# Performance work log

Hardware: AMD Instinct MI355X
Metric: run time of the kernel (lower is better)

Reference implementation:

```python
import jax, jax.numpy as jnp
from jax import lax
import numpy as np

D_MODEL = 1024
BATCH = 4
SEQ = 4096
DEPTH = 1

N_MEM = 256
EPS = 1e-6
NEG = -1e30
ML_HEADS = 4
ML_DH = 128
ML_WIDTH = ML_HEADS * ML_DH
ML_CHUNK = 64
ML_CONV = 4
NSA_HEADS = 8
NSA_KV = 2
NSA_DH = 64
NSA_WIDTH = NSA_HEADS * NSA_DH
NSA_KV_WIDTH = NSA_KV * NSA_DH
CMP_LEN = 32
CMP_STRIDE = 16
CMP_HIDDEN = 256
SEL_LEN = 64
SEL_TOP = 16
WINDOW = 512
Q_BLOCK = 128
FORCE_BONUS = 1e3
XA_HEADS = 4
XA_DH = 128
XA_WIDTH = XA_HEADS * XA_DH
N_BRANCH = 3
BRANCH_WIDTH = 512
D_FF = 4 * D_MODEL
IN_SPLITS = (ML_WIDTH, ML_WIDTH, ML_WIDTH, ML_WIDTH, ML_HEADS, ML_HEADS,
             NSA_WIDTH, NSA_KV_WIDTH, NSA_KV_WIDTH, NSA_KV_WIDTH, NSA_KV_WIDTH, NSA_KV_WIDTH, NSA_KV_WIDTH,
             3 * NSA_HEADS, XA_WIDTH, N_BRANCH * D_MODEL)
D_IN = 4 * ML_WIDTH + 2 * ML_HEADS + NSA_WIDTH + 6 * NSA_KV_WIDTH + 3 * NSA_HEADS + XA_WIDTH + N_BRANCH * D_MODEL
ML_F_OFF = 4 * ML_WIDTH + ML_HEADS


def rmsnorm(x, g):
    xf = x.astype(jnp.float32)
    y = xf * lax.rsqrt(jnp.mean(xf * xf, axis=-1, keepdims=True) + EPS)
    return (y * g.astype(jnp.float32)).astype(x.dtype)


def alibi_slopes(n):
    return jnp.asarray(2.0 ** (-8.0 * np.arange(1, n + 1) / n), dtype=jnp.float32)


def causal_dwconv(x, w):
    K = w.shape[0]
    T = x.shape[1]
    xp = jnp.pad(x, ((0, 0), (K - 1, 0), (0, 0)))
    y = xp[:, K - 1:K - 1 + T] * w[0]
    for j in range(1, K):
        y = y + xp[:, K - 1 - j:K - 1 - j + T] * w[j]
    return y


def mlstm_chunkwise(q, k, v, i_pre, f_pre):
    f32 = jnp.float32
    B, T, H, Dh = q.shape
    L = ML_CHUNK
    NC = T // L
    def chunks(a):
        return a.astype(f32).reshape(B, NC, L, H, Dh).transpose(0, 3, 1, 2, 4)
    qc, kc, vc = chunks(q), chunks(k) * (Dh ** -0.5), chunks(v)
    li = i_pre.astype(f32).reshape(B, NC, L, H).transpose(0, 3, 1, 2)
    lf = jax.nn.log_sigmoid(f_pre.astype(f32)).reshape(B, NC, L, H).transpose(0, 3, 1, 2)
    b = jnp.cumsum(lf, axis=-1)
    g = b[..., -1]
    causal = np.tril(np.ones((L, L), dtype=bool))
    logD = jnp.where(causal, b[..., :, None] - b[..., None, :] + li[..., None, :], -jnp.inf)
    w_end = g[..., None] - b + li
    m_loc = jnp.max(w_end, axis=-1)
    e = jnp.exp(w_end - m_loc[..., None])
    A = jnp.einsum('bhcs,bhcsk,bhcsv->bhckv', e, kc, vc)
    nA = jnp.einsum('bhcs,bhcsk->bhck', e, kc)

    def step(carry, xs):
        C, n, m = carry
        g_c, m_c, A_c, nA_c = xs
        m_new = jnp.maximum(g_c + m, m_c)
        a = jnp.exp(g_c + m - m_new)
        bb = jnp.exp(m_c - m_new)
        C_new = a[..., None, None] * C + bb[..., None, None] * A_c
        n_new = a[..., None] * n + bb[..., None] * nA_c
        return (C_new, n_new, m_new), (C, n, m)

    init = (jnp.zeros((B, H, Dh, Dh), f32), jnp.zeros((B, H, Dh), f32), jnp.zeros((B, H), f32))
    xs = (jnp.moveaxis(g, 2, 0), jnp.moveaxis(m_loc, 2, 0), jnp.moveaxis(A, 2, 0), jnp.moveaxis(nA, 2, 0))
    _, (C_prev, n_prev, m_prev) = lax.scan(step, init, xs)
    C_prev = jnp.moveaxis(C_prev, 0, 2)
    n_prev = jnp.moveaxis(n_prev, 0, 2)
    m_prev = jnp.moveaxis(m_prev, 0, 2)
    inter_log = b + m_prev[..., None]
    m_t = jnp.maximum(inter_log, jnp.max(logD, axis=-1))
    S = jnp.einsum('bhctd,bhcsd->bhcts', qc, kc) * jnp.exp(logD - m_t[..., None])
    sc = jnp.exp(inter_log - m_t)
    num = jnp.einsum('bhcts,bhcsv->bhctv', S, vc) + sc[..., None] * jnp.einsum('bhctk,bhckv->bhctv', qc, C_prev)
    den = jnp.sum(S, axis=-1) + sc * jnp.einsum('bhctk,bhck->bhct', qc, n_prev)
    h = num / jnp.maximum(jnp.abs(den), jnp.exp(-m_t))[..., None]
    return h.transpose(0, 2, 3, 1, 4).reshape(B, T, H, Dh)


def compress_blocks(kv, pe, w1, w2):
    B, T, G, dh = kv.shape
    nb = (T - CMP_LEN) // CMP_STRIDE + 1
    idx = np.arange(nb)[:, None] * CMP_STRIDE + np.arange(CMP_LEN)[None, :]
    blk = kv[:, idx] + pe[:, None, :]
    blk = blk.transpose(0, 1, 3, 2, 4).reshape(B, nb, G, CMP_LEN * dh)
    return jax.nn.gelu(blk @ w1) @ w2


def nsa_attention(q, kc, vc, ks, vs, kw, vw, gates):
    f32 = jnp.float32
    B, T, H, dh = q.shape
    G = kc.shape[2]
    R = H // G
    nbc = kc.shape[1]
    nbs = T // SEL_LEN
    topn = min(SEL_TOP, nbs)
    scale = dh ** -0.5
    slopes = alibi_slopes(H).reshape(G, R)
    cmp_end = jnp.asarray(np.arange(nbc) * CMP_STRIDE + CMP_LEN - 1, jnp.int32)
    cs = np.arange(nbc) * CMP_STRIDE
    js = np.arange(nbs) * SEL_LEN
    overlap = jnp.asarray(((cs[:, None] < js[None, :] + SEL_LEN) & (cs[:, None] + CMP_LEN > js[None, :])).astype(np.float32))
    qg = q.astype(f32).reshape(B, T, G, R, dh)
    gg = gates.astype(f32).reshape(B, T, G, R, 3)
    kc = kc.astype(f32)
    vc = vc.astype(f32)
    ks_blk = ks.astype(f32).reshape(B, nbs, SEL_LEN, G, dh).transpose(0, 3, 1, 2, 4)
    vs_blk = vs.astype(f32).reshape(B, nbs, SEL_LEN, G, dh).transpose(0, 3, 1, 2, 4)
    kw_pad = jnp.pad(kw.astype(f32), ((0, 0), (WINDOW, 0), (0, 0), (0, 0)))
    vw_pad = jnp.pad(vw.astype(f32), ((0, 0), (WINDOW, 0), (0, 0), (0, 0)))
    b_ix = jnp.arange(B)[:, None, None, None]
    g_ix = jnp.arange(G)[None, None, :, None]
    blk_ids = jnp.arange(nbs)

    def one_block(c):
        t0 = c * Q_BLOCK
        qb = lax.dynamic_slice_in_dim(qg, t0, Q_BLOCK, axis=1) * scale
        gb = lax.dynamic_slice_in_dim(gg, t0, Q_BLOCK, axis=1)
        tpos = t0 + jnp.arange(Q_BLOCK)
        dist_c = tpos[:, None] - cmp_end[None, :]
        s_c = jnp.einsum('bqgrd,bngd->bqgrn', qb, kc) - slopes[:, :, None] * dist_c[:, None, None, :]
        ok_c = (dist_c >= 0)[:, None, None, :]
        p_c = jax.nn.softmax(jnp.where(ok_c, s_c, NEG), axis=-1) * ok_c
        o_c = jnp.einsum('bqgrn,bngd->bqgrd', p_c, vc)
        imp = jnp.einsum('bqgrn,nj->bqgj', p_c, overlap)
        cur = tpos // SEL_LEN
        sel_ok = (blk_ids[None, :] <= cur[:, None])[:, None, :]
        forced = ((blk_ids[None, :] == 0) | (blk_ids[None, :] == cur[:, None]) | (blk_ids[None, :] == cur[:, None] - 1))[:, None, :]
        score = jnp.where(sel_ok, imp + jnp.where(forced, FORCE_BONUS, 0.0), NEG)
        _, idx = lax.top_k(score, topn)
        k_sel = ks_blk[b_ix, g_ix, idx].reshape(B, Q_BLOCK, G, topn * SEL_LEN, dh)
        v_sel = vs_blk[b_ix, g_ix, idx].reshape(B, Q_BLOCK, G, topn * SEL_LEN, dh)
        kpos = (idx[..., None] * SEL_LEN + jnp.arange(SEL_LEN)).reshape(B, Q_BLOCK, G, topn * SEL_LEN)
        dist_s = tpos[None, :, None, None] - kpos
        s_s = jnp.einsum('bqgrd,bqgkd->bqgrk', qb, k_sel) - slopes[None, None, :, :, None] * dist_s[:, :, :, None, :]
        ok_s = (dist_s >= 0)[:, :, :, None, :]
        p_s = jax.nn.softmax(jnp.where(ok_s, s_s, NEG), axis=-1)
        o_s = jnp.einsum('bqgrk,bqgkd->bqgrd', p_s, v_sel)
        k_win = lax.dynamic_slice_in_dim(kw_pad, t0, Q_BLOCK + WINDOW, axis=1)
        v_win = lax.dynamic_slice_in_dim(vw_pad, t0, Q_BLOCK + WINDOW, axis=1)
        wpos = t0 - WINDOW + jnp.arange(Q_BLOCK + WINDOW)
        dist_w = tpos[:, None] - wpos[None, :]
        ok_w = ((dist_w >= 0) & (dist_w < WINDOW) & (wpos[None, :] >= 0))[:, None, None, :]
        s_w = jnp.einsum('bqgrd,bkgd->bqgrk', qb, k_win) - slopes[:, :, None] * dist_w[:, None, None, :]
        p_w = jax.nn.softmax(jnp.where(ok_w, s_w, NEG), axis=-1)
        o_w = jnp.einsum('bqgrk,bkgd->bqgrd', p_w, v_win)
        return gb[..., 0:1] * o_c + gb[..., 1:2] * o_s + gb[..., 2:3] * o_w

    out = lax.map(one_block, jnp.arange(T // Q_BLOCK))
    return jnp.moveaxis(out, 0, 1).reshape(B, T, H * dh)


def memory_cross_attention(q, mem_n, w_mem_kv):
    f32 = jnp.float32
    B, T, _ = q.shape
    M = mem_n.shape[1]
    kv = mem_n @ w_mem_kv
    mk, mv = jnp.split(kv, 2, axis=-1)
    qh = q.astype(f32).reshape(B, T, XA_HEADS, XA_DH) * (XA_DH ** -0.5)
    mk = mk.astype(f32).reshape(B, M, XA_HEADS, XA_DH)
    mv = mv.astype(f32).reshape(B, M, XA_HEADS, XA_DH)
    p = jax.nn.softmax(jnp.einsum('bthd,bmhd->bhtm', qh, mk), axis=-1)
    return jnp.einsum('bhtm,bmhd->bthd', p, mv).reshape(B, T, XA_WIDTH)


def hybrid_layer(h, mem, g_mix, w_in, b_in, ml_conv, ml_norm_g, cmp_pe, cmp_w1, cmp_w2,
                 g_mem, w_mem_kv, w_branch, w_out, g_ffn, w_ff1, w_ff2):
    f32 = jnp.float32
    B, T, _ = h.shape
    dt = h.dtype
    u = rmsnorm(h, g_mix)
    proj = u @ w_in + b_in
    splits = [int(s) for s in np.cumsum(IN_SPLITS)[:-1]]
    (ml_q, ml_k, ml_v, ml_o, ml_i, ml_f, ns_q, ns_kc, ns_vc, ns_ks, ns_vs, ns_kw, ns_vw,
     ns_g, xa_q, mg) = jnp.split(proj, splits, axis=-1)
    qk = jax.nn.silu(causal_dwconv(jnp.concatenate([ml_q, ml_k], axis=-1), ml_conv))
    mq, mk = jnp.split(qk, 2, axis=-1)
    hml = mlstm_chunkwise(mq.reshape(B, T, ML_HEADS, ML_DH), mk.reshape(B, T, ML_HEADS, ML_DH),
                          ml_v.reshape(B, T, ML_HEADS, ML_DH), ml_i, ml_f)
    hml = (hml * lax.rsqrt(jnp.mean(hml * hml, axis=-1, keepdims=True) + EPS)).reshape(B, T, ML_WIDTH)
    y_ml = (jax.nn.sigmoid(ml_o.astype(f32)) * hml * ml_norm_g.astype(f32)).astype(dt)
    kc = compress_blocks(ns_kc.reshape(B, T, NSA_KV, NSA_DH), cmp_pe[0], cmp_w1[0], cmp_w2[0])
    vc = compress_blocks(ns_vc.reshape(B, T, NSA_KV, NSA_DH), cmp_pe[1], cmp_w1[1], cmp_w2[1])
    y_nsa = nsa_attention(ns_q.reshape(B, T, NSA_HEADS, NSA_DH), kc, vc,
                          ns_ks.reshape(B, T, NSA_KV, NSA_DH), ns_vs.reshape(B, T, NSA_KV, NSA_DH),
                          ns_kw.reshape(B, T, NSA_KV, NSA_DH), ns_vw.reshape(B, T, NSA_KV, NSA_DH),
                          jax.nn.sigmoid(ns_g)).astype(dt)
    y_xa = memory_cross_attention(xa_q, rmsnorm(mem, g_mem), w_mem_kv).astype(dt)
    ys = jnp.stack([y_ml, y_nsa, y_xa], axis=2)
    ups = jnp.einsum('btjc,jcd->btjd', ys, w_branch)
    gates = jax.nn.sigmoid(mg.reshape(B, T, N_BRANCH, D_MODEL))
    merged = jnp.sum(gates * ups, axis=2)
    h = h + merged @ w_out
    a = rmsnorm(h, g_ffn) @ w_ff1
    return h + jnp.square(jax.nn.relu(a)) @ w_ff2


def setup_inputs(seed: int = 0) -> dict:
    key = jax.random.key(seed)
# ... rest of the reference not shown
```

## Files before the change

### kernel.hip

```cpp
#include <hip/hip_runtime.h>
#include <hip/hip_cooperative_groups.h>
#include <cstdio>
namespace cg = cooperative_groups;
#include <stdint.h>

typedef unsigned short bf16_t;
__device__ __forceinline__ float bf2f(bf16_t v) { return __uint_as_float(((unsigned)v) << 16); }
__device__ __forceinline__ bf16_t f2bf(float f) { unsigned u = __float_as_uint(f); return (bf16_t)((u + 0x7fffu + ((u >> 16) & 1u)) >> 16); }

constexpr int NB = 4, T = 4096, M = NB * T, D = 1024, DIN = 6944, FF = 4096;
constexpr float EPS = 1e-6f;
constexpr int C_MLI = 2048, C_NSG = 3336, C_MG = 3872;
constexpr int P_MLQ = 0, P_MLK = 512, P_MLV = 1024, P_MLO = 1536, P_NSQ = 2048, P_KC = 2560, P_VC = 2688, P_KS = 2816, P_VS = 2944, P_KW = 3072, P_VW = 3200, P_XAQ = 3328, PW = 3840;
constexpr size_t MiB = 1u << 20;
constexpr size_t WS_U = 40 * MiB;
constexpr size_t WS_P = 72 * MiB;
constexpr size_t WS_Y = 200 * MiB;
constexpr size_t WS_S32 = 248 * MiB;
constexpr size_t WS_MEMKV = 250 * MiB;
constexpr size_t WS_KC = 252 * MiB;
constexpr size_t WS_VC = 252 * MiB + 512 * 1024;
constexpr size_t WS_NA = 253 * MiB;
constexpr size_t WS_G = 253 * MiB + 512 * 1024;
constexpr size_t WS_MLOC = 253 * MiB + 512 * 1024 + 4096;
// ... 591 lines not shown
    const float scale2 = 0.08838834764831845f * nsa::LOG2E;
    float mx = -INFINITY, l = 0.f; f32x4 o[8];
#pragma unroll
    for (int db = 0; db < 8; ++db) o[db] = (f32x4){0.f, 0.f, 0.f, 0.f};
    __syncthreads();
#pragma unroll 1
    for (int tile = 0; tile < 4; ++tile) {
        const NLAS char* Kb = lds + l_k(tile); const NLAS char* Vb = lds + l_v(tile);
        f32x4 s[4];
        { bf16x8 a[4][4];
#pragma unroll
          for (int kb = 0; kb < 4; ++kb)
#pragma unroll
              for (int ks = 0; ks < 4; ++ks) a[kb][ks] = *(const NLAS bf16x8*)(Kb + (kb * 16 + i) * RS + 16 * g + 64 * ks);
#pragma unroll
          for (int kb = 0; kb < 4; ++kb) s[kb] = mfma16(a[kb][0], qf[0], (f32x4){0.f, 0.f, 0.f, 0.f});
#pragma unroll
          for (int ks = 1; ks < 4; ++ks)
#pragma unroll
              for (int kb = 0; kb < 4; ++kb) s[kb] = mfma16(a[kb][ks], qf[ks], s[kb]); }
        float mt = -INFINITY;
#pragma unroll
        for (int kb = 0; kb < 4; ++kb)
#pragma unroll
            for (int r = 0; r < 4; ++r) { const float v = s[kb][r] * scale2; s[kb][r] = v; mt = fmaxf(mt, v); }
        mt = fmaxf(mt, __shfl_xor(mt, 16)); mt = fmaxf(mt, __shfl_xor(mt, 32));
        const float mn = fmaxf(mx, mt), alpha = __builtin_amdgcn_exp2f(mx - mn); float sum = 0.f;
#pragma unroll
        for (int kb = 0; kb < 4; ++kb)
#pragma unroll
            for (int r = 0; r < 4; ++r) { const float p = __builtin_amdgcn_exp2f(s[kb][r] - mn); s[kb][r] = p; sum += p; }
        l = l * alpha + sum; mx = mn;
#pragma unroll
        for (int db = 0; db < 8; ++db) o[db] = o[db] * alpha;
        const NLAS char* vb = Vb + (4 * g + (i >> 2)) * RS + (i & 3) * 8;
#pragma unroll
        for (int kk = 0; kk < 2; ++kk) {
            u32x4 pw; pw.x = pkbf(s[2 * kk][0], s[2 * kk][1]); pw.y = pkbf(s[2 * kk][2], s[2 * kk][3]); pw.z = pkbf(s[2 * kk + 1][0], s[2 * kk + 1][1]); pw.w = pkbf(s[2 * kk + 1][2], s[2 * kk + 1][3]);
            const bf16x8 pf = __builtin_bit_cast(bf16x8, pw);
            s16x4 lo[8], hi[8];
#pragma unroll
            for (int db = 0; db < 8; ++db) { const NLAS char* vp = vb + (2 * kk) * 16 * RS + db * 32; lo[db] = vtr(vp); hi[db] = vtr(vp + 16 * RS); }
#pragma unroll
            for (int db = 0; db < 8; ++db) o[db] = mfma16((bf16x8){lo[db][0], lo[db][1], lo[db][2], lo[db][3], hi[db][0], hi[db][1], hi[db][2], hi[db][3]}, pf, o[db]);
        }
    }
    l += __shfl_xor(l, 16); l += __shfl_xor(l, 32);
    const float inv = 1.f / l;
    bf16_t* yo = Yxa + m * 512 + h * 128 + 4 * g;
#pragma unroll
    for (int db = 0; db < 8; ++db) { u32x2 v; v.x = pkbf(o[db][0] * inv, o[db][1] * inv); v.y = pkbf(o[db][2] * inv, o[db][3] * inv); *(u32x2*)(yo + db * 16) = v; }
    __syncthreads();
}
__device__ __forceinline__ void memkv_tile(const bf16_t* MEMN, const bf16_t* Wmkv, bf16_t* MEMKV, int tile) {
    const int tid = threadIdx.x, lane = tid & 63, w = __builtin_amdgcn_readfirstlane(tid >> 6), i = lane & 15, g = lane >> 4;
    const int r0 = (tile >> 4) * 64 + (w >> 1) * 16, c0 = (tile & 15) * 64 + (w & 1) * 32;
    const bf16_t* ap = MEMN + (size_t)(r0 + i) * 1024 + 8 * g; const bf16_t* bp = Wmkv + (size_t)(c0 + i) * 1024 + 8 * g;
    f32x4 acc0 = (f32x4){0.f, 0.f, 0.f, 0.f}, acc1 = acc0;
#pragma unroll 1
    for (int k0 = 0; k0 < 32; k0 += 8) { bf16x8 a[8], b0[8], b1[8];
#pragma unroll
        for (int kk = 0; kk < 8; ++kk) { a[kk] = *(const bf16x8*)(ap + 32 * (k0 + kk)); b0[kk] = *(const bf16x8*)(bp + 32 * (k0 + kk)); b1[kk] = *(const bf16x8*)(bp + 16 * 1024 + 32 * (k0 + kk)); }
#pragma unroll
        for (int kk = 0; kk < 8; ++kk) { acc0 = mfma16(a[kk], b0[kk], acc0); acc1 = mfma16(a[kk], b1[kk], acc1); } }
#pragma unroll
    for (int r = 0; r < 4; ++r) { bf16_t* o = MEMKV + (size_t)(r0 + 4 * g + r) * 1024 + c0 + i; o[0] = f2bf(acc0[r]); o[16] = f2bf(acc1[r]); }
}
__device__ __forceinline__ void phase(NLAS char* lds, const bf16_t* P, const bf16_t* MEMKV, bf16_t* Yxa) {
#pragma unroll 1
    for (int u = blockIdx.x; u < 512; u += gridDim.x) unit(lds, P, MEMKV, Yxa, u >> 7, (u >> 5) & 3, u & 31);
}
}

namespace ml {
using nsa::bf16x8; using nsa::s16x4; using nsa::f32x4; using nsa::u32x4; using nsa::u32x2; using nsa::vtr; using nsa::mfma16; using nsa::pkbf;
constexpr int RS = 272, TB = 64 * RS, RSS = 144;
constexpr float KSCALE = 0.08838834764831845f;
__device__ __forceinline__ float scan_add(float v, int lane) {
#pragma unroll
    for (int o = 1; o < 64; o <<= 1) { const float u = __shfl_up(v, o); if (lane >= o) v += u; }
    return v; }
__device__ __forceinline__ float scan_max(float v, int lane) {
#pragma unroll
    for (int o = 1; o < 64; o <<= 1) { const float u = __shfl_up(v, o); if (lane >= o) v = fmaxf(v, u); }
    return v; }
__device__ __forceinline__ bf16x8 trpair(const NLAS char* p, int hi_off) { const s16x4 lo = vtr(p), hi = vtr(p + hi_off); return (bf16x8){lo[0], lo[1], lo[2], lo[3], hi[0], hi[1], hi[2], hi[3]}; }
__device__ __forceinline__ void load_conv(NLAS char* dst, const bf16_t* P, const float* cw, int colP, int cwc, size_t m0, int tseq0, int tid) {
    const int s = tid >> 3, c16 = (tid & 7) * 16;
    u32x4 raw[2][4]; f32x4 wv[2][4][2];
#pragma unroll
    for (int half = 0; half < 2; ++half) { const int c = c16 + half * 8;
#pragma unroll
        for (int j = 0; j < 4; ++j) { const bool ok = (tseq0 + s - j >= 0); const size_t row = m0 + s - (ok ? j : 0);
            raw[half][j] = *(const u32x4*)(P + row * PW + colP + c);
            const f32x4 w0 = *(const f32x4*)(cw + j * 1024 + cwc + c), w1 = *(const f32x4*)(cw + j * 1024 + cwc + c + 4); const f32x4 z = (f32x4){0.f, 0.f, 0.f, 0.f};
            wv[half][j][0] = ok ? w0 : z; wv[half][j][1] = ok ? w1 : z; } }
#pragma unroll
    for (int half = 0; half < 2; ++half) { const int c = c16 + half * 8; float acc[8];
#pragma unroll
        for (int e = 0; e < 8; ++e) acc[e] = 0.f;
#pragma unroll
        for (int j = 0; j < 4; ++j) { const u32x4 r4 = raw[half][j]; const f32x4 w0 = wv[half][j][0], w1 = wv[half][j][1];
            acc[0] += w0[0] * pg8::bflo(r4.x); acc[1] += w0[1] * pg8::bfhi(r4.x); acc[2] += w0[2] * pg8::bflo(r4.y); acc[3] += w0[3] * pg8::bfhi(r4.y);
            acc[4] += w1[0] * pg8::bflo(r4.z); acc[5] += w1[1] * pg8::bfhi(r4.z); acc[6] += w1[2] * pg8::bflo(r4.w); acc[7] += w1[3] * pg8::bfhi(r4.w); }
#pragma unroll
        for (int e = 0; e < 8; ++e) acc[e] = acc[e] * __builtin_amdgcn_rcpf(1.f + __expf(-acc[e]));
        u32x4 o; o.x = pkbf(acc[0], acc[1]); o.y = pkbf(acc[2], acc[3]); o.z = pkbf(acc[4], acc[5]); o.w = pkbf(acc[6], acc[7]);
        *(NLAS u32x4*)(dst + s * RS + c * 2) = o; }
}
struct RawT { u32x4 v[3]; };
__device__ __forceinline__ void raw_issue(RawT& r, const bf16_t* P, int colP, size_t m0, int tseq0, int tid) {
#pragma unroll
    for (int it = 0; it < 3; ++it) { int idx = tid + 512 * it; idx = idx < 1072 ? idx : 1071; const int row = idx >> 4, c = (idx & 15) * 8; const bool ok = (tseq0 + row - 3 >= 0);
        const u32x4 v = *(const u32x4*)(P + (ok ? m0 + row - 3 : m0) * PW + colP + c); r.v[it] = ok ? v : (u32x4){0u, 0u, 0u, 0u}; }
}
__device__ __forceinline__ void raw_store(NLAS char* dst, const RawT& r, int tid) {
#pragma unroll
    for (int it = 0; it < 3; ++it) { int idx = tid + 512 * it; idx = idx < 1072 ? idx : 1071; *(NLAS u32x4*)(dst + (idx >> 4) * RS + (idx & 15) * 16) = r.v[it]; }
}
// ... 105 lines not shown
      const NLAS f32x4* np = (const NLAS f32x4*)(nprev + part * 16); const f32x4 n0 = np[0], n1 = np[1], n2 = np[2], n3 = np[3];
      float a = pg8::bflo(q0.x) * n0[0] + pg8::bfhi(q0.x) * n0[1] + pg8::bflo(q0.y) * n0[2] + pg8::bfhi(q0.y) * n0[3] + pg8::bflo(q0.z) * n1[0] + pg8::bfhi(q0.z) * n1[1] + pg8::bflo(q0.w) * n1[2] + pg8::bfhi(q0.w) * n1[3]
              + pg8::bflo(q1.x) * n2[0] + pg8::bfhi(q1.x) * n2[1] + pg8::bflo(q1.y) * n2[2] + pg8::bfhi(q1.y) * n2[3] + pg8::bflo(q1.z) * n3[0] + pg8::bfhi(q1.z) * n3[1] + pg8::bflo(q1.w) * n3[2] + pg8::bfhi(q1.w) * n3[3];
      a += __shfl_xor(a, 1); a += __shfl_xor(a, 2); a += __shfl_xor(a, 4); if (part == 0) qn[tq] = a; }
    const int tb = w >> 1;
    {
        float rs[4] = {0.f, 0.f, 0.f, 0.f};
#pragma unroll
        for (int sbi = 0; sbi < 2; ++sbi) { const int sb = 2 * (w & 1) + sbi; f32x4 acc = (f32x4){0.f, 0.f, 0.f, 0.f};
            if (sb <= tb) {
#pragma unroll
                for (int ks = 0; ks < 4; ++ks) acc = mfma16(*(const NLAS bf16x8*)(lds + L_Q + (tb * 16 + i) * RS + (32 * ks + 8 * g) * 2), *(const NLAS bf16x8*)(lds + L_K + (sb * 16 + i) * RS + (32 * ks + 8 * g) * 2), acc); }
            const int sx = sb * 16 + i; const float cf = colf[sx];
#pragma unroll
            for (int r = 0; r < 4; ++r) { const int t = tb * 16 + 4 * g + r; const float v = (sx <= t) ? acc[r] * KSCALE * __expf(rowf[t] + cf) : 0.f; rs[r] += v;
                *(NLAS bf16_t*)(lds + L_S + t * RSS + sx * 2) = f2bf(v); } }
#pragma unroll
        for (int r = 0; r < 4; ++r) { float x = rs[r]; x += __shfl_xor(x, 1); x += __shfl_xor(x, 2); x += __shfl_xor(x, 4); x += __shfl_xor(x, 8); if (i == 0) denp[(w & 1) * 64 + tb * 16 + 4 * g + r] = x; }
    }
    __syncthreads();
    f32x4 a1[4], a2[4];
#pragma unroll
    for (int vb = 0; vb < 4; ++vb) { a1[vb] = (f32x4){0.f, 0.f, 0.f, 0.f}; a2[vb] = (f32x4){0.f, 0.f, 0.f, 0.f}; }
    const int vb0 = (w & 1) * 4, troff = (8 * g + (i >> 2)) * RS + (i & 3) * 8;
#pragma unroll
    for (int kk = 0; kk < 2; ++kk) { if (32 * kk <= tb * 16 + 15) { const bf16x8 sf = *(const NLAS bf16x8*)(lds + L_S + (tb * 16 + i) * RSS + (32 * kk + 8 * g) * 2);
#pragma unroll
        for (int vb = 0; vb < 4; ++vb) a1[vb] = mfma16(sf, trpair(lds + L_V + kk * 32 * RS + troff + (vb0 + vb) * 32, 4 * RS), a1[vb]); } }
#pragma unroll
    for (int ks = 0; ks < 4; ++ks) { const bf16x8 qf = *(const NLAS bf16x8*)(lds + L_Q + (tb * 16 + i) * RS + (32 * ks + 8 * g) * 2);
#pragma unroll
        for (int vb = 0; vb < 4; ++vb) a2[vb] = mfma16(qf, trpair(lds + L_C + ks * 32 * RS + troff + (vb0 + vb) * 32, 4 * RS), a2[vb]); }
    float hv[4][4], sq[4] = {0.f, 0.f, 0.f, 0.f};
#pragma unroll
    for (int r = 0; r < 4; ++r) { const int t = tb * 16 + 4 * g + r; const float sc = scv[t]; const float den = denp[t] + denp[64 + t] + sc * qn[t]; const float hd = 1.f / fmaxf(fabsf(den), emt[t]);
#pragma unroll
        for (int vb = 0; vb < 4; ++vb) { const float x = (a1[vb][r] + sc * a2[vb][r]) * hd; hv[vb][r] = x; sq[r] += x * x; } }
#pragma unroll
    for (int r = 0; r < 4; ++r) { float x = sq[r]; x += __shfl_xor(x, 1); x += __shfl_xor(x, 2); x += __shfl_xor(x, 4); x += __shfl_xor(x, 8); if (i == 0) ssq[(w & 1) * 64 + tb * 16 + 4 * g + r] = x; }
    __syncthreads();
#pragma unroll
    for (int r = 0; r < 4; ++r) { const int t = tb * 16 + 4 * g + r; const float rinv = rsqrtf((ssq[t] + ssq[64 + t]) * (1.f / 128.f) + EPS);
#pragma unroll
        for (int vb = 0; vb < 4; ++vb) { const int v = (vb0 + vb) * 16 + i; const float o = bf2f(*(const NLAS bf16_t*)(lds + L_RQ + t * RS + v * 2));
            *(NLAS bf16_t*)(lds + L_RK + t * RS + v * 2) = f2bf(__builtin_amdgcn_rcpf(1.f + __expf(-o)) * hv[vb][r] * rinv * ng[vb]); } }
    __syncthreads();
    { bf16_t* yp = Yml + (m0 + srow) * 512 + h * 128 + c16; *(u32x4*)yp = *(const NLAS u32x4*)(lds + L_RK + srow * RS + c16 * 2); *(u32x4*)(yp + 8) = *(const NLAS u32x4*)(lds + L_RK + srow * RS + c16 * 2 + 16); }
    __syncthreads();
}
}

namespace cmpr {
using nsa::bf16x8; using nsa::f32x4; using nsa::u32x4; using nsa::mfma16; using nsa::pkbf;
constexpr int RSX = 144, L_X = 0, L_PE = 272 * RSX  , L_H = L_PE + 8192, RSH = 528;
__device__ __forceinline__ void unit(NLAS char* lds, const bf16_t* P, const float* pe, const bf16_t* W1t, const bf16_t* W2t, bf16_t* KC, bf16_t* VC, int u) {
    const int tid = threadIdx.x, lane = tid & 63, w = __builtin_amdgcn_readfirstlane(tid >> 6), i = lane & 15, g = lane >> 4;
    const int nt = u & 15, gq = (u >> 4) & 1, b = (u >> 5) & 3, kv = u >> 7;
    const int pcol = (kv ? P_VC : P_KC) + gq * 64, tok0 = 256 * nt;
    for (int ch = tid; ch < 272 * 8; ch += 512) { const int row = ch >> 3, c8 = (ch & 7) * 8, tok = tok0 + row;
        u32x4 v = (u32x4){0u, 0u, 0u, 0u}; if (tok < T) v = *(const u32x4*)(P + ((size_t)b * T + tok) * PW + pcol + c8);
        *(NLAS u32x4*)(lds + L_X + row * RSX + c8 * 2) = v; }
    for (int e = tid; e < 2048; e += 512) ((NLAS float*)(lds + L_PE))[e] = pe[kv * 2048 + e];
    __syncthreads();
    f32x4 acc[2]; acc[0] = (f32x4){0.f, 0.f, 0.f, 0.f}; acc[1] = acc[0];
    const bf16_t* wb = W1t + ((size_t)kv * 256 + 32 * w + i) * 2048 + 8 * g;
#define CMPR_LOAD(dst, k0_) { _Pragma("unroll") for (int kk = 0; kk < 8; ++kk) { dst[kk][0] = *(const bf16x8*)(wb + 32 * ((k0_) + kk)); dst[kk][1] = *(const bf16x8*)(wb + 16 * 2048 + 32 * ((k0_) + kk)); } }
#define CMPR_COMP(src, k0_) { _Pragma("unroll") for (int kk = 0; kk < 8; ++kk) { const int ks = (k0_) + kk, l = ks >> 1, dh = ks & 1; \
            const u32x4 raw = *(const NLAS u32x4*)(lds + L_X + (16 * i + l) * RSX + dh * 64 + 16 * g); \
            const NLAS float* pp = (const NLAS float*)(lds + L_PE) + l * 64 + dh * 32 + 8 * g; const f32x4 p0 = *(const NLAS f32x4*)pp, p1 = *(const NLAS f32x4*)(pp + 4); \
            u32x4 a; a.x = pkbf(pg8::bflo(raw.x) + p0[0], pg8::bfhi(raw.x) + p0[1]); a.y = pkbf(pg8::bflo(raw.y) + p0[2], pg8::bfhi(raw.y) + p0[3]); \
            a.z = pkbf(pg8::bflo(raw.z) + p1[0], pg8::bfhi(raw.z) + p1[1]); a.w = pkbf(pg8::bflo(raw.w) + p1[2], pg8::bfhi(raw.w) + p1[3]); \
            const bf16x8 af = __builtin_bit_cast(bf16x8, a); \
            acc[0] = mfma16(af, src[kk][0], acc[0]); acc[1] = mfma16(af, src[kk][1], acc[1]); } }
    { bf16x8 bA[8][2], bB[8][2];
      CMPR_LOAD(bA, 0)
#pragma unroll 1
      for (int k0 = 0; k0 < 64; k0 += 16) { CMPR_LOAD(bB, k0 + 8) CMPR_COMP(bA, k0) if (k0 + 16 < 64) CMPR_LOAD(bA, k0 + 16) CMPR_COMP(bB, k0 + 8) } }
#undef CMPR_LOAD
#undef CMPR_COMP
#pragma unroll
    for (int cb = 0; cb < 2; ++cb)
#pragma unroll
        for (int r = 0; r < 4; ++r) { const float x = acc[cb][r], uu = 0.7978845608028654f * (x + 0.044715f * x * x * x); const float gl = x * __builtin_amdgcn_rcpf(1.f + __expf(-2.f * uu));
            *(NLAS bf16_t*)(lds + L_H + (4 * g + r) * RSH + (32 * w + cb * 16 + i) * 2) = f2bf(gl); }
    __syncthreads();
    if (w < 4) { f32x4 o = (f32x4){0.f, 0.f, 0.f, 0.f}; const bf16_t* w2 = W2t + ((size_t)kv * 64 + 16 * w + i) * 256 + 8 * g;
#pragma unroll
        for (int ks = 0; ks < 8; ++ks) o = mfma16(*(const NLAS bf16x8*)(lds + L_H + i * RSH + (32 * ks + 8 * g) * 2), *(const bf16x8*)(w2 + 32 * ks), o);
        bf16_t* dst = (kv ? VC : KC);
#pragma unroll
        for (int r = 0; r < 4; ++r) dst[((size_t)(b * 256 + 16 * nt + 4 * g + r) * 2 + gq) * 64 + 16 * w + i] = f2bf(o[r]); }
    __syncthreads();
}
}

#define LAS __attribute__((address_space(3)))
constexpr int NTHREADS = 512, LDS_BYTES = 147456;
constexpr size_t WS_WIN = 1 * MiB, WS_WG = 9 * MiB, WS_WBR = 15 * MiB, WS_WOUT = 18 * MiB, WS_WFF1 = 20 * MiB, WS_WFF2 = 28 * MiB, WS_WMKV = 36 * MiB, WS_WC1 = 38 * MiB;
constexpr size_t WS_BIASP = 253 * MiB + 768 * 1024, WS_XCH = 254 * MiB;
#define XB_TMO      128
#define XB_XCNT(j)  (256  + 64 * (j))
#define XB_XSUB(j)  (1280 + 64 * (j))
#define XB_XGEN(j)  (2304 + 64 * (j))
#define XB_TOP      3328
#define XB_TOPGEN   3392
#define XCD_BAR_WORDS 3456
#define XB_SPIN_CAP (1u << 18)

__device__ __forceinline__ unsigned xb_ld(unsigned* p)              { return __hip_atomic_load(p, __ATOMIC_RELAXED, __HIP_MEMORY_SCOPE_AGENT); }
__device__ __forceinline__ unsigned xb_add(unsigned* p, unsigned v) { return __hip_atomic_fetch_add(p, v, __ATOMIC_RELAXED, __HIP_MEMORY_SCOPE_AGENT); }
__device__ __forceinline__ unsigned xb_xcc_id() { return (unsigned)__builtin_amdgcn_s_getreg((3 << 11) | 20) & 0xFu; }
#define XB_SPIN(cond, bar) do { unsigned _sp = 0; while (cond) { __builtin_amdgcn_s_sleep(1); \
    if ((++_sp & 255u) == 0u) { if (xb_ld(&(bar)[XB_TMO])) break; if (_sp > XB_SPIN_CAP) { atomicAdd(&(bar)[XB_TMO], 1u); break; } } } } while (0)

struct XcdBarrier {
    unsigned* bar; unsigned x;
    volatile LAS unsigned* st;
};

__device__ __forceinline__ XcdBarrier xcd_barrier_post(unsigned* bar, volatile LAS unsigned* st) {
    XcdBarrier b; b.bar = bar; b.x = xb_xcc_id(); b.st = st;
    if (threadIdx.x == 0) (void)xb_add(&bar[XB_XCNT(b.x)], 1u);
    return b;
}
__device__ __forceinline__ void xcd_barrier_complete(unsigned* bar, unsigned x, unsigned& nloc, unsigned& nx) {
    const unsigned G = gridDim.x * gridDim.y * gridDim.z;
    unsigned sum, cnt, mine, sp = 0u;
    for (;;) {
        sum = 0u; cnt = 0u; mine = 0u;
#pragma unroll
        for (unsigned j = 0; j < 16; ++j) { const unsigned c = xb_ld(&bar[XB_XCNT(j)]); sum += c; cnt += (c > 0u) ? 1u : 0u; mine = (j == x) ? c : mine; }
        if (sum == G) break;
// ... 86 lines not shown
    float* NA = (float*)(ws + WS_NA); float* Gc = (float*)(ws + WS_G); float* Mloc = (float*)(ws + WS_MLOC); float* Mprev = (float*)(ws + WS_MPREV);
    bf16_t* Abuf = (bf16_t*)out;
    bf16_t* GATES = P; bf16_t* MERGED = U; bf16_t* AFFN = U; bf16_t* HBUF = P;
    bf16_t* Wi = (bf16_t*)(ws + WS_WIN); bf16_t* Wg = (bf16_t*)(ws + WS_WG); bf16_t* Wbr = (bf16_t*)(ws + WS_WBR); bf16_t* Wo = (bf16_t*)(ws + WS_WOUT);
    bf16_t* Wf1 = (bf16_t*)(ws + WS_WFF1); bf16_t* Wf2 = (bf16_t*)(ws + WS_WFF2); bf16_t* Wmkv = (bf16_t*)(ws + WS_WMKV);
    float* biasP = (float*)(ws + WS_BIASP); bf16_t* Wc1 = (bf16_t*)(ws + WS_WC1); bf16_t* Wc2 = (bf16_t*)(ws + WS_BIASP + 65536);
    const int tid = threadIdx.x, lane = tid & 63, wave = __builtin_amdgcn_readfirstlane(tid >> 6);
    const int G = gridDim.x, bid = blockIdx.x;
    const int lo = a.ph_lo, hi = a.ph_hi;
    volatile LAS unsigned* xbst = (volatile LAS unsigned*)(lds3 + LDS_BYTES - 64);
    if (tid < 2) xbst[tid] = 0u;
    __syncthreads();
    const XcdBarrier bar = xcd_barrier_post((unsigned*)ws, xbst);
    if (tid == 0) __hip_atomic_store((unsigned*)ws + 12544 + bid, xb_xcc_id() + 1u, __ATOMIC_RELAXED, __HIP_MEMORY_SCOPE_AGENT);
#define PHASE(k) if (lo <= (k) && (k) < hi)
#define SEAM(k) if (lo <= (k) && (k) + 1 < hi) xcd_barrier(bar)
    PHASE(0) {
        LAS float* scr = (LAS float*)(lds3 + wave * 16384);
        const int gw = bid * 8 + wave, NGW = G * 8;
        constexpr int I0 = 16 * 64, I1 = 16 * 40, I2 = 16 * 16, I3 = 16 * 96, I4 = 8 * 32, I5 = 16 * 32, I6 = 16 * 128, I7 = 64 * 32, I8 = 16 * 32;
        constexpr int I9 = 32 * 8, I10 = 4 * 2;
        constexpr int NITEMS = I0 + I1 + I2 + I3 + 3 * I4 + I5 + I6 + I7 + I8 + 2 * I9 + 2 * I10;
        for (int it = gw; it < NITEMS; it += NGW) {
            int r = it;
            if (r < I0) { tr_item(w_in, DIN, 2048, 1024, Wi, 0, scr, r, lane); continue; } r -= I0;
            if (r < I1) { tr_item(w_in + 2056, DIN, 1280, 1024, Wi, 2048, scr, r, lane); continue; } r -= I1;
            if (r < I2) { tr_item(w_in + 3360, DIN, 512, 1024, Wi, 3328, scr, r, lane); continue; } r -= I2;
            if (r < I3) { tr_item(w_in + C_MG, DIN, 3072, 1024, Wg, 0, scr, r, lane); continue; } r -= I3;
            if (r < 3 * I4) { const int j = r / I4; tr_item(w_branch + (size_t)j * 512 * 1024, 1024, 1024, 512, Wbr + (size_t)j * 1024 * 512, 0, scr, r % I4, lane); continue; } r -= 3 * I4;
            if (r < I5) { tr_item(w_out, 1024, 1024, 1024, Wo, 0, scr, r, lane); continue; } r -= I5;
            if (r < I6) { tr_item(w_ff1, FF, FF, 1024, Wf1, 0, scr, r, lane); continue; } r -= I6;
            if (r < I7) { tr_item(w_ff2, 1024, 1024, FF, Wf2, 0, scr, r, lane); continue; } r -= I7;
            if (r < I8) { tr_item(w_mem_kv, 1024, 1024, 1024, Wmkv, 0, scr, r, lane); continue; } r -= I8;
            if (r < 2 * I9) { const int kv = r / I9; tr_item(cmp_w1 + (size_t)kv * 2048 * 256, 256, 256, 2048, Wc1 + (size_t)kv * 256 * 2048, 0, scr, r % I9, lane); continue; } r -= 2 * I9;
            { const int kv = r / I10; tr_item(cmp_w2 + (size_t)kv * 256 * 64, 64, 64, 256, Wc2 + (size_t)kv * 64 * 256, 0, scr, r % I10, lane); }
        }
        for (int i = bid * NTHREADS + tid; i < 256 * 1024; i += G * NTHREADS) { const int r = i >> 10, k = i & 1023; bf16_t v = 0;
            if (r < 32) v = f2bf(w_in[(size_t)k * DIN + small_src_col(r)]);
            else if (r >= 128 && r < 160) { const float w = w_in[(size_t)k * DIN + small_src_col(r - 128)]; v = f2bf(w - bf2f(f2bf(w))); }
            Wi[(size_t)(3840 + r) * 1024 + k] = v; }
        for (int c = bid * NTHREADS + tid; c < 4096; c += G * NTHREADS) { float v = 0.f;
            if (c < 2048) v = b_in[c]; else if (c < 3328) v = b_in[c + 8]; else if (c < 3840) v = b_in[c + 32]; else if (c < 3872) v = b_in[small_src_col(c - 3840)];
            biasP[c] = v; }
        for (int m = gw; m < M; m += NGW) rms_row_wave(x + (size_t)m * D, g_mix, U + (size_t)m * D, lane);
        for (int m = gw; m < 1024; m += NGW) rms_row_wave(mem + (size_t)m * D, g_mem, MEMN + (size_t)m * D, lane);
    }
    SEAM(0);
    PHASE(1) {
        { pg8::Gemm g{U, Wi, M, 4096, D}; pg8::StaticOrder S; S.init(M, 4096, G, bid);
          pg8::EpiStore<0> E{P, biasP, S32, PW, 15};
          pg8::gemm_phase<pg8::EpiStore<0>, pg8::StaticOrder, true, true>(lds3, g, S, E); }
    }
    SEAM(1);
    PHASE(2) { for (int tl_ = bid; tl_ < 256; tl_ += G) xa::memkv_tile(MEMN, Wmkv, MEMKV, tl_);
               for (int ci = bid; ci < 1024; ci += G) ml::m1_unit((NLAS char*)lds_raw, P, ml_conv, S32, Abuf, NA, Gc, Mloc, ci);
               for (int u = bid; u < 256; u += G) cmpr::unit((NLAS char*)lds_raw, P, cmp_pe, Wc1, Wc2, KC, VC, u);
    }
    SEAM(2);
    PHASE(3) { unsigned* m2cnt = (unsigned*)ws + 12288;
               ml::m2_items(Abuf, NA, Gc, Mloc, Mprev);
               asm volatile("s_waitcnt vmcnt(0)" ::: "memory"); __syncthreads();
               if (tid == 0) { __builtin_amdgcn_fence(__ATOMIC_RELEASE, "agent"); asm volatile("s_waitcnt vmcnt(0)" ::: "memory"); __hip_atomic_fetch_add(m2cnt, 1u, __ATOMIC_RELAXED, __HIP_MEMORY_SCOPE_AGENT); }
               nsa::phase((NLAS char*)lds_raw, P, S32, KC, VC, Ynsa);
               xa::phase((NLAS char*)lds_raw, P, MEMKV, Yxa);
               if (tid == 0) { unsigned sp = 0; while (__hip_atomic_load(m2cnt, __ATOMIC_RELAXED, __HIP_MEMORY_SCOPE_AGENT) < (unsigned)G) { __builtin_amdgcn_s_sleep(2); if (++sp > (1u << 22)) break; }
                               __builtin_amdgcn_fence(__ATOMIC_ACQUIRE, "agent"); asm volatile("s_waitcnt vmcnt(0)" ::: "memory"); }
               __syncthreads();
               for (int ci = bid; ci < 1024; ci += G) ml::m3_unit((NLAS char*)lds_raw, P, ml_conv, S32, Abuf, NA, Mprev, ml_norm_g, Yml, ci); }
    SEAM(4);
    unsigned* gcnt = (unsigned*)ws + 13312 + 16 * (bid & 63);
    bool panel_sync = false;
    if (G == 256) { volatile LAS unsigned* flag = (volatile LAS unsigned*)(lds3 + LDS_BYTES - 48);
        if (wave == 0) { const unsigned* xt = (const unsigned*)ws + 12544; unsigned x0 = 0, same = 1;
            for (int k = 0; k < 4; ++k) { const unsigned xv = __hip_atomic_load(xt + lane + 64 * k, __ATOMIC_RELAXED, __HIP_MEMORY_SCOPE_AGENT); if (k == 0) x0 = xv; same &= (xv == x0 && xv != 0u) ? 1u : 0u; }
            const unsigned long long all = __ballot(same != 0u); if (lane == 0) flag[0] = (all == ~0ull) ? 1u : 0u; }
        __syncthreads();
        panel_sync = flag[0] != 0u; }
    const bool light = true;
#define PSEAM(k, n) if (lo <= (k) && (k) + 1 < hi) { if (panel_sync) group_barrier(gcnt, 4u * (n), light); else xcd_barrier(bar); }
    PHASE(5) { pg8::Gemm g{U, Wg, M, 3072, D}; pg8::StaticOrder S; S.init(M, 3072, G, bid);
               pg8::EpiStore<1> E{GATES, b_in + C_MG, nullptr, 4096, -1};
               pg8::gemm_phase<pg8::EpiStore<1>, pg8::StaticOrder, true, true>(lds3, g, S, E); }
    PSEAM(5, 1);
    PHASE(6) { pg8::Gemm g{Yml, Wbr, M, 1024, 512}; pg8::MergeOrder S; S.so.init(M, 1024, G, bid); S.sa = (size_t)M * 512 * 2; S.sb = (size_t)1024 * 512 * 2;
               pg8::EpiMergeG E{GATES, (bf16_t*)out, MERGED};
               pg8::gemm_phase<pg8::EpiMergeG, pg8::MergeOrder, true, true>(lds3, g, S, E); }
    PSEAM(6, 2);
    PHASE(7) { pg8::Gemm g{MERGED, Wo, M, 1024, D}; pg8::StaticOrder S; S.init(M, 1024, G, bid);
               pg8::EpiResRms E{x, out, nullptr, AFFN, g_ffn, (float*)(ws + WS_XCH), (unsigned*)ws + 4096};
               pg8::gemm_phase<pg8::EpiResRms, pg8::StaticOrder, false, true>(lds3, g, S, E); }
    PSEAM(7, 3);
    PHASE(9) { pg8::Gemm g{AFFN, Wf1, M, FF, D}; pg8::StaticOrder S; S.init(M, FF, G, bid);
               pg8::EpiStore<2> E{HBUF, nullptr, nullptr, FF, -1};
               pg8::gemm_phase<pg8::EpiStore<2>, pg8::StaticOrder, true, true>(lds3, g, S, E); }
    PSEAM(9, 4);
    PHASE(10) { pg8::Gemm g{HBUF, Wf2, M, 1024, FF}; pg8::StaticOrder S; S.init(M, 1024, G, bid);
                pg8::EpiResRms E{out, nullptr, out, nullptr, g_final, (float*)(ws + WS_XCH + 262144), (unsigned*)ws + 4096 + 4096};
                pg8::gemm_phase<pg8::EpiResRms, pg8::StaticOrder, false, true>(lds3, g, S, E); }
}
constexpr int N_PHASES = 12;
extern "C" void kernel_launch(void* const* d_in, const int* in_sizes, int n_in, void* d_out, int out_size, void* d_ws, size_t ws_size, hipStream_t stream) {
    static int grid = 0;
    if (grid == 0) {
        int dev = 0, cus = 0, per_cu = 0;
        (void)hipGetDevice(&dev); (void)hipDeviceGetAttribute(&cus, hipDeviceAttributeMultiprocessorCount, dev);
        (void)hipFuncSetAttribute((const void*)mega, hipFuncAttributeMaxDynamicSharedMemorySize, LDS_BYTES);
        (void)hipOccupancyMaxActiveBlocksPerMultiprocessor(&per_cu, (const void*)mega, NTHREADS, LDS_BYTES);
// ... 16 lines not shown
```

Before: 1.000 ms.

## Stage memkv and compression GEMM operands through double-buffered LDS

The memory-KV projection tile and the compression MLP first layer previously had each wave read its operand fragments directly from global memory. Both now load cooperative tiles into double-buffered LDS, with register prefetch of the next K chunks, and waves read MFMA fragments from shared memory. In the compression unit, the positional-embedding add is also moved into the one-time activation staging pass instead of being redone per fragment. This aims to cut redundant global loads and improve coalescing, at the cost of more barriers and LDS traffic per K step.

```diff
diff --git a/kernel.hip b/kernel.hip
--- a/kernel.hip
+++ b/kernel.hip
@@ -667,19 +667,34 @@
     for (int db = 0; db < 8; ++db) { u32x2 v; v.x = pkbf(o[db][0] * inv, o[db][1] * inv); v.y = pkbf(o[db][2] * inv, o[db][3] * inv); *(u32x2*)(yo + db * 16) = v; }
     __syncthreads();
 }
-__device__ __forceinline__ void memkv_tile(const bf16_t* MEMN, const bf16_t* Wmkv, bf16_t* MEMKV, int tile) {
+__device__ __forceinline__ void memkv_tile(NLAS char* lds, const bf16_t* MEMN, const bf16_t* Wmkv, bf16_t* MEMKV, int tile) {
+    constexpr int RSK = 528, TBK = 64 * RSK;
     const int tid = threadIdx.x, lane = tid & 63, w = __builtin_amdgcn_readfirstlane(tid >> 6), i = lane & 15, g = lane >> 4;
-    const int r0 = (tile >> 4) * 64 + (w >> 1) * 16, c0 = (tile & 15) * 64 + (w & 1) * 32;
-    const bf16_t* ap = MEMN + (size_t)(r0 + i) * 1024 + 8 * g; const bf16_t* bp = Wmkv + (size_t)(c0 + i) * 1024 + 8 * g;
+    const int r0 = (tile >> 4) * 64, c0 = (tile & 15) * 64;
+    const bf16_t* ap = MEMN + (size_t)(r0 + (tid >> 5)) * 1024 + (tid & 31) * 8; const bf16_t* bp = Wmkv + (size_t)(c0 + (tid >> 5)) * 1024 + (tid & 31) * 8;
+    const int soff = (tid >> 5) * RSK + (tid & 31) * 16;
+    u32x4 ra[4], rb[4];
+#define MKV_LOAD(kc) { _Pragma("unroll") for (int q = 0; q < 4; ++q) { ra[q] = *(const u32x4*)(ap + (size_t)q * 16 * 1024 + (kc) * 256); rb[q] = *(const u32x4*)(bp + (size_t)q * 16 * 1024 + (kc) * 256); } }
+#define MKV_STORE(buf) { _Pragma("unroll") for (int q = 0; q < 4; ++q) { *(NLAS u32x4*)(lds + (buf) * 2 * TBK + soff + q * 16 * RSK) = ra[q]; *(NLAS u32x4*)(lds + (buf) * 2 * TBK + TBK + soff + q * 16 * RSK) = rb[q]; } }
     f32x4 acc0 = (f32x4){0.f, 0.f, 0.f, 0.f}, acc1 = acc0;
-#pragma unroll 1
-    for (int k0 = 0; k0 < 32; k0 += 8) { bf16x8 a[8], b0[8], b1[8];
-#pragma unroll
-        for (int kk = 0; kk < 8; ++kk) { a[kk] = *(const bf16x8*)(ap + 32 * (k0 + kk)); b0[kk] = *(const bf16x8*)(bp + 32 * (k0 + kk)); b1[kk] = *(const bf16x8*)(bp + 16 * 1024 + 32 * (k0 + kk)); }
-#pragma unroll
-        for (int kk = 0; kk < 8; ++kk) { acc0 = mfma16(a[kk], b0[kk], acc0); acc1 = mfma16(a[kk], b1[kk], acc1); } }
-#pragma unroll
-    for (int r = 0; r < 4; ++r) { bf16_t* o = MEMKV + (size_t)(r0 + 4 * g + r) * 1024 + c0 + i; o[0] = f2bf(acc0[r]); o[16] = f2bf(acc1[r]); }
+    MKV_LOAD(0) MKV_STORE(0) MKV_LOAD(1)
+    __syncthreads();
+    const int arow = ((w >> 1) * 16 + i) * RSK + 16 * g, brow = ((w & 1) * 32 + i) * RSK + 16 * g;
+#pragma unroll
+    for (int kc = 0; kc < 4; ++kc) { const int buf = kc & 1;
+        if (kc < 3) MKV_STORE(buf ^ 1)
+        if (kc < 2) MKV_LOAD(kc + 2)
+        const NLAS char* A = lds + buf * 2 * TBK; const NLAS char* B = A + TBK;
+        bf16x8 af[8], b0[8], b1[8];
+#pragma unroll
+        for (int ks = 0; ks < 8; ++ks) { af[ks] = *(const NLAS bf16x8*)(A + arow + ks * 64); b0[ks] = *(const NLAS bf16x8*)(B + brow + ks * 64); b1[ks] = *(const NLAS bf16x8*)(B + brow + 16 * RSK + ks * 64); }
+#pragma unroll
+        for (int ks = 0; ks < 8; ++ks) { acc0 = mfma16(af[ks], b0[ks], acc0); acc1 = mfma16(af[ks], b1[ks], acc1); }
+        __syncthreads(); }
+#undef MKV_LOAD
+#undef MKV_STORE
+#pragma unroll
+    for (int r = 0; r < 4; ++r) { bf16_t* o = MEMKV + (size_t)(r0 + (w >> 1) * 16 + 4 * g + r) * 1024 + c0 + (w & 1) * 32 + i; o[0] = f2bf(acc0[r]); o[16] = f2bf(acc1[r]); }
 }
 __device__ __forceinline__ void phase(NLAS char* lds, const bf16_t* P, const bf16_t* MEMKV, bf16_t* Yxa) {
 #pragma unroll 1
@@ -891,32 +906,38 @@
 
 namespace cmpr {
 using nsa::bf16x8; using nsa::f32x4; using nsa::u32x4; using nsa::mfma16; using nsa::pkbf;
-constexpr int RSX = 144, L_X = 0, L_PE = 272 * RSX  , L_H = L_PE + 8192, RSH = 528;
+constexpr int RSA = 4112, L_A = 0, RSB = 144, TBB = 256 * RSB, L_B = 16 * RSA, L_H = L_B, RSH = 528;
+static_assert(L_B + 2 * TBB <= 147392 - 64, "cmpr LDS map");
 __device__ __forceinline__ void unit(NLAS char* lds, const bf16_t* P, const float* pe, const bf16_t* W1t, const bf16_t* W2t, bf16_t* KC, bf16_t* VC, int u) {
     const int tid = threadIdx.x, lane = tid & 63, w = __builtin_amdgcn_readfirstlane(tid >> 6), i = lane & 15, g = lane >> 4;
     const int nt = u & 15, gq = (u >> 4) & 1, b = (u >> 5) & 3, kv = u >> 7;
     const int pcol = (kv ? P_VC : P_KC) + gq * 64, tok0 = 256 * nt;
-    for (int ch = tid; ch < 272 * 8; ch += 512) { const int row = ch >> 3, c8 = (ch & 7) * 8, tok = tok0 + row;
-        u32x4 v = (u32x4){0u, 0u, 0u, 0u}; if (tok < T) v = *(const u32x4*)(P + ((size_t)b * T + tok) * PW + pcol + c8);
-        *(NLAS u32x4*)(lds + L_X + row * RSX + c8 * 2) = v; }
-    for (int e = tid; e < 2048; e += 512) ((NLAS float*)(lds + L_PE))[e] = pe[kv * 2048 + e];
+    const bf16_t* bp = W1t + ((size_t)kv * 256 + (tid >> 3)) * 2048 + (tid & 7) * 8; const int bso = (tid >> 3) * RSB + (tid & 7) * 16;
+    u32x4 r0[4], r1[4], r2[4], r3[4];
+#define CMPR_LOAD(dst, kc) { _Pragma("unroll") for (int q = 0; q < 4; ++q) dst[q] = *(const u32x4*)(bp + (size_t)q * 64 * 2048 + (kc) * 64); }
+#define CMPR_STORE(src, buf) { _Pragma("unroll") for (int q = 0; q < 4; ++q) *(NLAS u32x4*)(lds + L_B + (buf) * TBB + bso + q * 64 * RSB) = src[q]; }
+    CMPR_LOAD(r0, 0) CMPR_LOAD(r1, 1) CMPR_LOAD(r2, 2) CMPR_LOAD(r3, 3)
+#pragma unroll
+    for (int q = 0; q < 8; ++q) { const int p = tid + 512 * q, n = p >> 8, l = (p >> 3) & 31, c8 = (p & 7) * 8, tok = tok0 + 16 * n + l;
+        u32x4 v = *(const u32x4*)(P + ((size_t)b * T + (tok < T ? tok : T - 1)) * PW + pcol + c8); if (tok >= T) v = (u32x4){0u, 0u, 0u, 0u};
+        const float* pa = pe + kv * 2048 + l * 64 + c8; const f32x4 a0 = *(const f32x4*)pa, a1 = *(const f32x4*)(pa + 4);
+        u32x4 o; o.x = pkbf(pg8::bflo(v.x) + a0[0], pg8::bfhi(v.x) + a0[1]); o.y = pkbf(pg8::bflo(v.y) + a0[2], pg8::bfhi(v.y) + a0[3]); o.z = pkbf(pg8::bflo(v.z) + a1[0], pg8::bfhi(v.z) + a1[1]); o.w = pkbf(pg8::bflo(v.w) + a1[2], pg8::bfhi(v.w) + a1[3]);
+        *(NLAS u32x4*)(lds + L_A + n * RSA + (l * 64 + c8) * 2) = o; }
+    CMPR_STORE(r0, 0)
     __syncthreads();
     f32x4 acc[2]; acc[0] = (f32x4){0.f, 0.f, 0.f, 0.f}; acc[1] = acc[0];
-    const bf16_t* wb = W1t + ((size_t)kv * 256 + 32 * w + i) * 2048 + 8 * g;
-#define CMPR_LOAD(dst, k0_) { _Pragma("unroll") for (int kk = 0; kk < 8; ++kk) { dst[kk][0] = *(const bf16x8*)(wb + 32 * ((k0_) + kk)); dst[kk][1] = *(const bf16x8*)(wb + 16 * 2048 + 32 * ((k0_) + kk)); } }
-#define CMPR_COMP(src, k0_) { _Pragma("unroll") for (int kk = 0; kk < 8; ++kk) { const int ks = (k0_) + kk, l = ks >> 1, dh = ks & 1; \
-            const u32x4 raw = *(const NLAS u32x4*)(lds + L_X + (16 * i + l) * RSX + dh * 64 + 16 * g); \
-            const NLAS float* pp = (const NLAS float*)(lds + L_PE) + l * 64 + dh * 32 + 8 * g; const f32x4 p0 = *(const NLAS f32x4*)pp, p1 = *(const NLAS f32x4*)(pp + 4); \
-            u32x4 a; a.x = pkbf(pg8::bflo(raw.x) + p0[0], pg8::bfhi(raw.x) + p0[1]); a.y = pkbf(pg8::bflo(raw.y) + p0[2], pg8::bfhi(raw.y) + p0[3]); \
-            a.z = pkbf(pg8::bflo(raw.z) + p1[0], pg8::bfhi(raw.z) + p1[1]); a.w = pkbf(pg8::bflo(raw.w) + p1[2], pg8::bfhi(raw.w) + p1[3]); \
-            const bf16x8 af = __builtin_bit_cast(bf16x8, a); \
-            acc[0] = mfma16(af, src[kk][0], acc[0]); acc[1] = mfma16(af, src[kk][1], acc[1]); } }
-    { bf16x8 bA[8][2], bB[8][2];
-      CMPR_LOAD(bA, 0)
+    const int aro = i * RSA + 16 * g, bro = (32 * w + i) * RSB + 16 * g;
+#define CMPR_STEP(kc, cur, nxt) { if ((kc) + 1 < 32) CMPR_STORE(nxt, ((kc) + 1) & 1) if ((kc) + 4 < 32) CMPR_LOAD(cur, (kc) + 4) \
+        { const NLAS char* B = lds + L_B + ((kc) & 1) * TBB + bro; const NLAS char* A = lds + L_A + aro + (kc) * 128; \
+          const bf16x8 a0 = *(const NLAS bf16x8*)A, a1 = *(const NLAS bf16x8*)(A + 64); \
+          acc[0] = mfma16(a0, *(const NLAS bf16x8*)B, acc[0]); acc[1] = mfma16(a0, *(const NLAS bf16x8*)(B + 16 * RSB), acc[1]); \
+          acc[0] = mfma16(a1, *(const NLAS bf16x8*)(B + 64), acc[0]); acc[1] = mfma16(a1, *(const NLAS bf16x8*)(B + 16 * RSB + 64), acc[1]); } \
+        __syncthreads(); }
 #pragma unroll 1
-      for (int k0 = 0; k0 < 64; k0 += 16) { CMPR_LOAD(bB, k0 + 8) CMPR_COMP(bA, k0) if (k0 + 16 < 64) CMPR_LOAD(bA, k0 + 16) CMPR_COMP(bB, k0 + 8) } }
+    for (int k4 = 0; k4 < 32; k4 += 4) { CMPR_STEP(k4, r0, r1) CMPR_STEP(k4 + 1, r1, r2) CMPR_STEP(k4 + 2, r2, r3) CMPR_STEP(k4 + 3, r3, r0) }
 #undef CMPR_LOAD
-#undef CMPR_COMP
+#undef CMPR_STORE
+#undef CMPR_STEP
 #pragma unroll
     for (int cb = 0; cb < 2; ++cb)
 #pragma unroll
@@ -1109,7 +1130,7 @@
           pg8::gemm_phase<pg8::EpiStore<0>, pg8::StaticOrder, true, true>(lds3, g, S, E); }
     }
     SEAM(1);
-    PHASE(2) { for (int tl_ = bid; tl_ < 256; tl_ += G) xa::memkv_tile(MEMN, Wmkv, MEMKV, tl_);
+    PHASE(2) { for (int tl_ = bid; tl_ < 256; tl_ += G) xa::memkv_tile((NLAS char*)lds_raw, MEMN, Wmkv, MEMKV, tl_);
                for (int ci = bid; ci < 1024; ci += G) ml::m1_unit((NLAS char*)lds_raw, P, ml_conv, S32, Abuf, NA, Gc, Mloc, ci);
                for (int u = bid; u < 256; u += G) cmpr::unit((NLAS char*)lds_raw, P, cmp_pe, Wc1, Wc2, KC, VC, u);
     }
```

Result: faster. 970.4 us (-3.0%).
